# Kernel optimization log

Hardware: AMD Instinct MI355X
Metric: run time of the kernel (lower is better)

Reference implementation:

```python
"""Hybrid streaming-encoder residual block (1 layer).

Per layer:
  xn = RMSNorm(x)
  proj = xn @ w_in   (one combined projection; columns partitioned among the
                      MLA latent/rope columns, the FoX q/k/v/forget columns and
                      the two branch-gate blocks)
  branch A: multi-head latent attention (low-rank q and kv compression with
            RMSNorm, decoupled shared rotary key), block-causal chunk mask
  branch B: forgetting attention (FoX): softmax logits + cumulative log-forget
            bias, per-frame causal, no rotary
  each branch -> D_MODEL via its own projection; merged by per-channel sigmoid
  gates from xn; one output projection; residual add
  squared-ReLU MLP (pre-RMSNorm), residual add
Final RMSNorm.

Inputs: x (BATCH, SEQ, D_MODEL) float32 plus per-layer weights (leading DEPTH axis).
Output: (BATCH, SEQ, D_MODEL).
"""
import math
import jax, jax.numpy as jnp
from jax import lax

D_MODEL = 2048
BATCH = 4
SEQ = 8192
DEPTH = 1

CHUNK = 64
Q_BLOCK = 128

MLA_HEADS = 8
MLA_Q_LORA = 512
MLA_KV_LORA = 256
MLA_NOPE = 128
MLA_ROPE = 64
MLA_V = 128
ROPE_THETA = 10000.0

FOX_HEADS = 8
FOX_HEAD_DIM = 128

D_FF = 4 * D_MODEL

EPS = 1e-6

OFF_CQ = 0
OFF_CKV = OFF_CQ + MLA_Q_LORA
OFF_KR = OFF_CKV + MLA_KV_LORA
OFF_FQ = OFF_KR + MLA_ROPE
OFF_FK = OFF_FQ + FOX_HEADS * FOX_HEAD_DIM
OFF_FV = OFF_FK + FOX_HEADS * FOX_HEAD_DIM
OFF_FF = OFF_FV + FOX_HEADS * FOX_HEAD_DIM
OFF_G = OFF_FF + FOX_HEADS
D_IN = OFF_G + 2 * D_MODEL


def rmsnorm(x, g):
    xf = x.astype(jnp.float32)
    y = xf * lax.rsqrt(jnp.mean(xf * xf, axis=-1, keepdims=True) + EPS)
    return (y * g.astype(jnp.float32)).astype(x.dtype)


def rope_tables(seq_len):
    pos = jnp.arange(seq_len, dtype=jnp.float32)
    inv = 1.0 / (ROPE_THETA ** (jnp.arange(0, MLA_ROPE, 2, dtype=jnp.float32) / MLA_ROPE))
    ang = pos[:, None] * inv[None, :]
    return jnp.cos(ang), jnp.sin(ang)


def apply_rope(x, cos, sin):
    half = x.shape[-1] // 2
    x1, x2 = x[..., :half], x[..., half:]
    c = cos.astype(x.dtype)
    s = sin.astype(x.dtype)
    return jnp.concatenate([x1 * c - x2 * s, x1 * s + x2 * c], axis=-1)


def block_attention(q, k, v, scale, chunk_causal, cum=None):
    """Softmax attention swept over Q_BLOCK-query blocks.
    q: (B,H,S,Dq) k: (B,H,S,Dq) v: (B,H,S,Dv); cum: optional (B,H,S) cumulative
    log-forget values giving logit bias cum[t] - cum[s].
    chunk_causal=True: key chunk <= query chunk; else key pos <= query pos."""
    B, H, S, Dq = q.shape
    Dv = v.shape[-1]
    nb = S // Q_BLOCK
    qb = q.reshape(B, H, nb, Q_BLOCK, Dq).transpose(2, 0, 1, 3, 4)
    k_pos = jnp.arange(S)
    xs = (jnp.arange(nb), qb)
    if cum is not None:
        cb = cum.reshape(B, H, nb, Q_BLOCK).transpose(2, 0, 1, 3)
        xs = xs + (cb,)

    def one_block(args):
        i, q_blk = args[0], args[1]
        s = jnp.einsum('bhqd,bhkd->bhqk', q_blk, k,
                       preferred_element_type=jnp.float32) * scale
        q_pos = i * Q_BLOCK + jnp.arange(Q_BLOCK)
        if chunk_causal:
            mask = (k_pos // CHUNK)[None, :] <= (q_pos // CHUNK)[:, None]
        else:
            mask = k_pos[None, :] <= q_pos[:, None]
        if cum is not None:
            c_blk = args[2]
            s = s + c_blk[..., :, None] - cum[:, :, None, :]
        s = jnp.where(mask, s, -jnp.inf)
        p = jax.nn.softmax(s, axis=-1)
        return jnp.einsum('bhqk,bhkd->bhqd', p.astype(v.dtype), v)

    out = lax.map(one_block, xs)
    return out.transpose(1, 2, 0, 3, 4).reshape(B, H, S, Dv)


def mla_branch(proj, q_norm, w_uq, kv_norm, w_ukv, cos, sin):
    B, S, _ = proj.shape
    cq = rmsnorm(proj[..., OFF_CQ:OFF_CKV], q_norm)
    q = (cq @ w_uq).reshape(B, S, MLA_HEADS, MLA_NOPE + MLA_ROPE).transpose(0, 2, 1, 3)
    ckv = rmsnorm(proj[..., OFF_CKV:OFF_KR], kv_norm)
    kv = (ckv @ w_ukv).reshape(B, S, MLA_HEADS, MLA_NOPE + MLA_V).transpose(0, 2, 1, 3)
    k_nope, v = kv[..., :MLA_NOPE], kv[..., MLA_NOPE:]
    k_rope = apply_rope(proj[:, None, :, OFF_KR:OFF_FQ], cos, sin)
    q = jnp.concatenate([q[..., :MLA_NOPE], apply_rope(q[..., MLA_NOPE:], cos, sin)], axis=-1)
    k = jnp.concatenate(
        [k_nope, jnp.broadcast_to(k_rope, (B, MLA_HEADS, S, MLA_ROPE))], axis=-1)
    o = block_attention(q, k, v, 1.0 / math.sqrt(MLA_NOPE + MLA_ROPE), chunk_causal=True)
    return o.transpose(0, 2, 1, 3).reshape(B, S, MLA_HEADS * MLA_V)


def fox_branch(proj, f_bias):
    B, S, _ = proj.shape

    def heads(a):
        return a.reshape(B, S, FOX_HEADS, FOX_HEAD_DIM).transpose(0, 2, 1, 3)

    q = heads(proj[..., OFF_FQ:OFF_FK])
    k = heads(proj[..., OFF_FK:OFF_FV])
    v = heads(proj[..., OFF_FV:OFF_FF])
    logf = jax.nn.log_sigmoid((proj[..., OFF_FF:OFF_G] + f_bias).astype(jnp.float32))
    cum = jnp.cumsum(logf, axis=1).transpose(0, 2, 1)
    o = block_attention(q, k, v, 1.0 / math.sqrt(FOX_HEAD_DIM), chunk_causal=False, cum=cum)
    return o.transpose(0, 2, 1, 3).reshape(B, S, FOX_HEADS * FOX_HEAD_DIM)


def setup_inputs(seed: int = 0) -> dict:
    key = jax.random.key(seed)
    ks = jax.random.split(key, 20)
    f32 = jnp.float32

    def w(k, shape, fan_in):
        return jax.random.normal(k, shape, f32) * (fan_in ** -0.5)

    def gain(k, shape):
        return 1.0 + 0.02 * jax.random.normal(k, shape, f32)

    return {
        "x": jax.random.normal(ks[0], (BATCH, SEQ, D_MODEL), f32),
        "attn_norm": gain(ks[1], (DEPTH, D_MODEL)),
        "w_in": w(ks[2], (DEPTH, D_MODEL, D_IN), D_MODEL),
        "fox_f_bias": jax.random.uniform(ks[3], (DEPTH, FOX_HEADS), f32, 1.0, 6.0),
        "q_norm": gain(ks[4], (DEPTH, MLA_Q_LORA)),
        "w_uq": w(ks[5], (DEPTH, MLA_Q_LORA, MLA_HEADS * (MLA_NOPE + MLA_ROPE)), MLA_Q_LORA),
        "kv_norm": gain(ks[6], (DEPTH, MLA_KV_LORA)),
        "w_ukv": w(ks[7], (DEPTH, MLA_KV_LORA, MLA_HEADS * (MLA_NOPE + MLA_V)), MLA_KV_LORA),
        "w_mla_branch": w(ks[8], (DEPTH, MLA_HEADS * MLA_V, D_MODEL), MLA_HEADS * MLA_V),
        "w_fox_branch": w(ks[9], (DEPTH, FOX_HEADS * FOX_HEAD_DIM, D_MODEL), FOX_HEADS * FOX_HEAD_DIM),
        "w_out": w(ks[10], (DEPTH, D_MODEL, D_MODEL), D_MODEL),
        "mlp_norm": gain(ks[11], (DEPTH, D_MODEL)),
        "w_up": w(ks[12], (DEPTH, D_MODEL, D_FF), D_MODEL),
        "w_down": w(ks[13], (DEPTH, D_FF, D_MODEL), D_FF),
        "final_norm": gain(ks[14], (D_MODEL,)),
    }


def reference(x, attn_norm, w_in, fox_f_bias, q_norm, w_uq, kv_norm, w_ukv,
              w_mla_branch, w_fox_branch, w_out, mlp_norm, w_up, w_down, final_norm):
    S = x.shape[1]
    cos, sin = rope_tables(S)
    h = x
    for l in range(DEPTH):
        xn = rmsnorm(h, attn_norm[l])
        proj = xn @ w_in[l]
        y_mla = mla_branch(proj, q_norm[l], w_uq[l], kv_norm[l], w_ukv[l], cos, sin) @ w_mla_branch[l]
        y_fox = fox_branch(proj, fox_f_bias[l]) @ w_fox_branch[l]
        gates = jax.nn.sigmoid(proj[..., OFF_G:])
        g_mla, g_fox = gates[..., :D_MODEL], gates[..., D_MODEL:]
        h = h + (g_mla * y_mla + g_fox * y_fox) @ w_out[l]
        hn = rmsnorm(h, mlp_norm[l])
        u = jnp.square(jax.nn.relu(hn @ w_up[l]))
        h = h + u @ w_down[l]
    return rmsnorm(h, final_norm)
```

## Files before the change

### kernel.hip

```cpp
#include <hip/hip_runtime.h>
#include <hip/hip_bf16.h>
#include <hip/hip_cooperative_groups.h>
#include <cstdio>
#include <cstdint>
namespace cg = cooperative_groups;

#ifndef MK_MULTI
#define MK_MULTI 0
#endif

#ifndef OWN_GEMM
#define OWN_GEMM 1
#endif
#ifndef OWN_ATT
#define OWN_ATT 1
#endif
#ifndef OWN_ROWS
#define OWN_ROWS 1
#endif
constexpr int BATCH = 4, SEQ = 8192, DMODEL = 2048, MROWS = BATCH * SEQ, DIN = 8008, NPROJ = 8192, DFF = 8192;
constexpr float EPS = 1e-6f;
enum { EM_PROJ = 0, EM_QUP, EM_KVUP, EM_BR1, EM_BR2, EM_OUT, EM_UP, EM_DOWN };
namespace pg8 {
#define PG8_LAS __attribute__((address_space(3)))
// ... 10 lines not shown
struct Unit { int pm, pn; };
struct Gemm { const bf16_t* A; const bf16_t* Bt; int M, N, K; };

struct StaticOrder {
    int nM, nN, nwg, G, c;
    __host__ __device__ void init(int M, int N, int G_, int c_) { nM = M / BM; nN = N / BM; nwg = nM * nN; G = G_; c = c_; }
    __host__ __device__ bool next(int i, Unit& u) const {
        const long L = (long)i * G + c; if (L >= nwg) return false;
        int wgid = (int)L; { const int q = nwg / NXCD, r = nwg % NXCD, xcd = wgid % NXCD, off = wgid / NXCD; wgid = (xcd < r ? xcd * (q + 1) : r * (q + 1) + (xcd - r) * q) + off; }
        const int nig = WGM * nN, gid = wgid / nig, fm = gid * WGM, gsz = (nM - fm) < WGM ? (nM - fm) : WGM;
        u.pm = fm + ((wgid % nig) % gsz); u.pn = (wgid % nig) / gsz; return true;
    }
    __device__ __forceinline__ void a_ready(const Unit&) const {}
    __device__ __forceinline__ void done(const Unit&) const {}
};

typedef float f32x2c_t __attribute__((ext_vector_type(2))); typedef __bf16 bf16x2c_t __attribute__((ext_vector_type(2)));
__device__ __forceinline__ unsigned cvt_pk_bf16(float lo, float hi) { f32x2c_t v = {lo, hi}; bf16x2c_t b = __builtin_convertvector(v, bf16x2c_t); return __builtin_bit_cast(unsigned, b); }
typedef float f32x2 __attribute__((ext_vector_type(2)));
typedef unsigned u32x2 __attribute__((ext_vector_type(2)));
__device__ __forceinline__ u32x4 pack8(f32x4 a, f32x4 b) { u32x4 w; w.x = cvt_pk_bf16(a[0], a[1]); w.y = cvt_pk_bf16(a[2], a[3]); w.z = cvt_pk_bf16(b[0], b[1]); w.w = cvt_pk_bf16(b[2], b[3]); return w; }
__device__ __forceinline__ void unpack8(u32x4 w, f32x4& a, f32x4& b) {
    a[0] = __uint_as_float(w.x << 16); a[1] = __uint_as_float(w.x & 0xffff0000u); a[2] = __uint_as_float(w.y << 16); a[3] = __uint_as_float(w.y & 0xffff0000u);
    b[0] = __uint_as_float(w.z << 16); b[1] = __uint_as_float(w.z & 0xffff0000u); b[2] = __uint_as_float(w.w << 16); b[3] = __uint_as_float(w.w & 0xffff0000u); }
__device__ __forceinline__ void rope8(f32x4& a, f32x4& b, const float* tab) {
    const f32x4 t0 = *(const f32x4*)tab, t1 = *(const f32x4*)(tab + 4);
    float x1, x2;
    x1 = a[0]; x2 = a[1]; a[0] = x1 * t0[0] - x2 * t0[1]; a[1] = x1 * t0[1] + x2 * t0[0];
    x1 = a[2]; x2 = a[3]; a[2] = x1 * t0[2] - x2 * t0[3]; a[3] = x1 * t0[3] + x2 * t0[2];
    x1 = b[0]; x2 = b[1]; b[0] = x1 * t1[0] - x2 * t1[1]; b[1] = x1 * t1[1] + x2 * t1[0];
    x1 = b[2]; x2 = b[3]; b[2] = x1 * t1[2] - x2 * t1[3]; b[3] = x1 * t1[3] + x2 * t1[2];
}
__device__ __forceinline__ void rope8v(f32x4& a, f32x4& b, const f32x4 t0, const f32x4 t1) {
    float x1, x2;
    x1 = a[0]; x2 = a[1]; a[0] = x1 * t0[0] - x2 * t0[1]; a[1] = x1 * t0[1] + x2 * t0[0];
    x1 = a[2]; x2 = a[3]; a[2] = x1 * t0[2] - x2 * t0[3]; a[3] = x1 * t0[3] + x2 * t0[2];
    x1 = b[0]; x2 = b[1]; b[0] = x1 * t1[0] - x2 * t1[1]; b[1] = x1 * t1[1] + x2 * t1[0];
    x1 = b[2]; x2 = b[3]; b[2] = x1 * t1[2] - x2 * t1[3]; b[3] = x1 * t1[3] + x2 * t1[2];
}
__device__ __forceinline__ float sigm(float v) { return __builtin_amdgcn_rcpf(1.f + __expf(-v)); }
__device__ __forceinline__ float sumsq8(f32x4 a, f32x4 b) { return (a[0] * a[0] + a[1] * a[1]) + (a[2] * a[2] + a[3] * a[3]) + (b[0] * b[0] + b[1] * b[1]) + (b[2] * b[2] + b[3] * b[3]); }
__device__ __forceinline__ void ssq_commit(float* p, float s, int fq) { s += __shfl_xor(s, 16); s += __shfl_xor(s, 32); if (fq == 0) *p = s; }
template <int NS> __device__ __forceinline__ float ssq_sum(const float* p) { float s = 0.f;
#pragma unroll
    for (int i = 0; i < NS / 4; ++i) { const f32x4 v = *(const f32x4*)(p + 4 * i); s += (v[0] + v[1]) + (v[2] + v[3]); } return s; }

template <int NS> __device__ __forceinline__ float ssq_sum_sh(const float* p, int fq) {
    float s;
    if (NS == 32) { const f32x4 a = *(const f32x4*)(p + 8 * fq), b = *(const f32x4*)(p + 8 * fq + 4); s = ((a[0] + a[1]) + (a[2] + a[3])) + ((b[0] + b[1]) + (b[2] + b[3])); }
    else if (NS == 8) { s = p[2 * fq] + p[2 * fq + 1]; }
    else { s = p[fq]; }
    s += __shfl_xor(s, 16); s += __shfl_xor(s, 32); return s;
}
struct Epi {
    static constexpr bool PERM = true, AFTER_DRAIN = false;
    int mode;
    bf16_t *CQ, *CKV, *KR, *FQKV, *GATES, *QM, *KN, *VM, *MIX, *TMP, *H1B, *U;
    float *FF, *SQ, *SKV, *SH1, *SH2, *OUT; const float* X; const float* ROPE; const float* GN; unsigned* PCNT; int fuse8;
    __device__ __forceinline__ void operator()(f32x4 (&acc)[2][2][4][2], const Unit& u, int wr, int wc, int fr, int fq) const {
        const int rowb = u.pm * BM + wr * 64 + fr, colb = u.pn * BM + wc * 32 + 8 * fq;
        constexpr size_t MR = (size_t)MROWS; (void)MR;
#define ROWOF(ai, m) ((size_t)(rowb + (ai) * HALF + (m) * 16))
        if (mode == EM_PROJ) {
            const int pn = u.pn;
#pragma unroll
            for (int ai = 0; ai < 2; ++ai)
#pragma unroll
                for (int m = 0; m < 4; ++m) { const size_t rw = ROWOF(ai, m); const int row = (int)rw;
                    if (pn < 3) { float ss = 0.f;
#pragma unroll
                        for (int bj = 0; bj < 2; ++bj) { const int col = colb + bj * HALF; const f32x4 v0 = acc[ai][bj][m][0], v1 = acc[ai][bj][m][1]; ss += sumsq8(v0, v1);
                            if (pn < 2) *(u32x4*)(CQ + rw * 512 + col) = pack8(v0, v1); else *(u32x4*)(CKV + rw * 256 + (col - 512)) = pack8(v0, v1); }
                        if (pn < 2) ssq_commit(SQ + rw * 8 + pn * 4 + wc, ss, fq); else ssq_commit(SKV + rw * 4 + wc, ss, fq);
                    } else if (pn == 3) {
                        const int lc = wc * 32 + 8 * fq;
                        if (lc < 64) { if (m == 0) {
                                f32x4 tb[4][2];
#pragma unroll
                                for (int mm = 0; mm < 4; ++mm) { const float* tp = ROPE + ((ROWOF(ai, mm) & (size_t)(SEQ - 1)) * 32 + (size_t)(lc >> 1)) * 2; tb[mm][0] = *(const f32x4*)tp; tb[mm][1] = *(const f32x4*)(tp + 4); }
#pragma unroll
                                for (int mm = 0; mm < 4; ++mm) { f32x4 v0 = acc[ai][0][mm][0], v1 = acc[ai][0][mm][1]; rope8v(v0, v1, tb[mm][0], tb[mm][1]); *(u32x4*)(KR + ROWOF(ai, mm) * 64 + lc) = pack8(v0, v1); } } }
                        else if (lc == 64) { *(f32x4*)(FF + rw * 8) = acc[ai][0][m][0]; *(f32x4*)(FF + rw * 8 + 4) = acc[ai][0][m][1]; }
                    } else if (pn < 16) {
                        const int t = (pn - 4) >> 2;
#pragma unroll
                        for (int bj = 0; bj < 2; ++bj) { const int col = colb + bj * HALF - 1024 - t * 1024; *(u32x4*)(FQKV + (size_t)t * MR * 1024 + rw * 1024 + col) = pack8(acc[ai][bj][m][0], acc[ai][bj][m][1]); }
                    } else {
#pragma unroll
                        for (int bj = 0; bj < 2; ++bj) { const int col = colb + bj * HALF - 4096; f32x4 v0 = acc[ai][bj][m][0], v1 = acc[ai][bj][m][1];
#pragma unroll
                            for (int i = 0; i < 4; ++i) { v0[i] = sigm(v0[i]); v1[i] = sigm(v1[i]); }
                            *(u32x4*)(GATES + rw * 4096 + col) = pack8(v0, v1); }
                    }
                }
        } else if (mode == EM_QUP || mode == EM_KVUP || mode == EM_UP) {
            float rsv[2][4];
#pragma unroll
            for (int ai = 0; ai < 2; ++ai)
#pragma unroll
                for (int m = 0; m < 4; ++m) { const size_t rw = ROWOF(ai, m);
                    rsv[ai][m] = mode == EM_QUP ? ssq_sum_sh<8>(SQ + rw * 8, fq) * (1.f / 512.f) : mode == EM_KVUP ? ssq_sum_sh<4>(SKV + rw * 4, fq) * (1.f / 256.f) : ssq_sum_sh<32>(SH1 + rw * 32, fq) * (1.f / 2048.f); }
#pragma unroll
            for (int ai = 0; ai < 2; ++ai)
#pragma unroll
                for (int m = 0; m < 4; ++m) rsv[ai][m] = rsqrtf(rsv[ai][m] + EPS);
            if (mode == EM_QUP) {
                const int g0 = (u.pn * 8 + wc) % 6, g1 = (u.pn * 8 + 4 + wc) % 6;
#pragma unroll
                for (int am = 0; am < 4; ++am) { const int ai = am >> 1, mb = (am & 1) * 2;
                    f32x4 tb[4][2][2];
#pragma unroll
                    for (int m = mb; m < mb + 2; ++m)
#pragma unroll
                        for (int bj = 0; bj < 2; ++bj) { const int g = bj ? g1 : g0;
                            if (g >= 4) { const float* tp = ROPE + ((ROWOF(ai, m) & (size_t)(SEQ - 1)) * 32 + (size_t)(((g - 4) * 32 + 8 * fq) >> 1)) * 2; tb[m][bj][0] = *(const f32x4*)tp; tb[m][bj][1] = *(const f32x4*)(tp + 4); } }
#pragma unroll
                    for (int m = mb; m < mb + 2; ++m) { const size_t rw = ROWOF(ai, m); const float rs = rsv[ai][m];
#pragma unroll
                        for (int bj = 0; bj < 2; ++bj) { const int col = colb + bj * HALF, g = bj ? g1 : g0; f32x4 v0 = acc[ai][bj][m][0] * rs, v1 = acc[ai][bj][m][1] * rs;
                            if (g >= 4) rope8v(v0, v1, tb[m][bj][0], tb[m][bj][1]);
                            *(u32x4*)(QM + rw * 1536 + col) = pack8(v0, v1); } }
                }
            } else if (mode == EM_KVUP) {
#pragma unroll
                for (int ai = 0; ai < 2; ++ai)
#pragma unroll
                    for (int m = 0; m < 4; ++m) { const size_t rw = ROWOF(ai, m); const float rs = rsv[ai][m];
#pragma unroll
                        for (int bj = 0; bj < 2; ++bj) { const int col = colb + bj * HALF; const f32x4 v0 = acc[ai][bj][m][0] * rs, v1 = acc[ai][bj][m][1] * rs;
                            if (u.pn < 4) *(u32x4*)(KN + rw * 1024 + col) = pack8(v0, v1); else *(u32x4*)(VM + rw * 1024 + (col - 1024)) = pack8(v0, v1); } }
            } else {
#pragma unroll
                for (int ai = 0; ai < 2; ++ai)
#pragma unroll
                    for (int m = 0; m < 4; ++m) { const size_t rw = ROWOF(ai, m); const float rs = rsv[ai][m];
#pragma unroll
                        for (int bj = 0; bj < 2; ++bj) { const int col = colb + bj * HALF; f32x4 v0 = acc[ai][bj][m][0], v1 = acc[ai][bj][m][1];
#pragma unroll
                            for (int i = 0; i < 4; ++i) { float a = fmaxf(v0[i], 0.f) * rs, b = fmaxf(v1[i], 0.f) * rs; v0[i] = a * a; v1[i] = b * b; }
                            *(u32x4*)(U + rw * 8192 + col) = pack8(v0, v1); } }
            }
        } else if (mode == EM_BR1) {
            u32x4 gt[2][4][2];
#pragma unroll
            for (int ai = 0; ai < 2; ++ai)
#pragma unroll
                for (int m = 0; m < 4; ++m)
#pragma unroll
                    for (int bj = 0; bj < 2; ++bj) gt[ai][m][bj] = *(const u32x4*)(GATES + ROWOF(ai, m) * 4096 + colb + bj * HALF);
#pragma unroll
            for (int ai = 0; ai < 2; ++ai)
#pragma unroll
                for (int m = 0; m < 4; ++m)
#pragma unroll
                    for (int bj = 0; bj < 2; ++bj) { f32x4 g0, g1; unpack8(gt[ai][m][bj], g0, g1);
                        *(u32x4*)(TMP + ROWOF(ai, m) * 2048 + colb + bj * HALF) = pack8(acc[ai][bj][m][0] * g0, acc[ai][bj][m][1] * g1); }
        } else if (mode == EM_BR2) {
#pragma unroll
            for (int ai = 0; ai < 2; ++ai) {
                u32x4 gt[4][2], tt[4][2];
#pragma unroll
                for (int m = 0; m < 4; ++m)
#pragma unroll
                    for (int bj = 0; bj < 2; ++bj) { gt[m][bj] = *(const u32x4*)(GATES + ROWOF(ai, m) * 4096 + 2048 + colb + bj * HALF); tt[m][bj] = *(const u32x4*)(TMP + ROWOF(ai, m) * 2048 + colb + bj * HALF); }
#pragma unroll
                for (int m = 0; m < 4; ++m)
#pragma unroll
                    for (int bj = 0; bj < 2; ++bj) { f32x4 g0, g1, t0, t1; unpack8(gt[m][bj], g0, g1); unpack8(tt[m][bj], t0, t1);
                        *(u32x4*)(MIX + ROWOF(ai, m) * 2048 + colb + bj * HALF) = pack8(t0 + acc[ai][bj][m][0] * g0, t1 + acc[ai][bj][m][1] * g1); }
            }
        } else if (mode == EM_DOWN && !fuse8) {
#pragma unroll
            for (int ai = 0; ai < 2; ++ai)
#pragma unroll
                for (int m = 0; m < 4; ++m) { const size_t rw = ROWOF(ai, m); float ss = 0.f;
#pragma unroll
                    for (int bj = 0; bj < 2; ++bj) { const size_t o = rw * 2048 + colb + bj * HALF; f32x4 r0, r1; unpack8(*(const u32x4*)(H1B + o), r0, r1); const f32x4 h0 = r0 + acc[ai][bj][m][0], h1 = r1 + acc[ai][bj][m][1];
                        *(f32x4*)(OUT + o) = h0; *(f32x4*)(OUT + o + 4) = h1; ss += sumsq8(h0, h1); }
                    ssq_commit(SH2 + rw * 32 + u.pn * 4 + wc, ss, fq); }
        } else if (mode == EM_OUT) {
            const float* RES = X;
#pragma unroll
            for (int ai = 0; ai < 2; ++ai) {
                f32x4 xin[4][2][2];
#pragma unroll
                for (int m = 0; m < 4; ++m)
#pragma unroll
                    for (int bj = 0; bj < 2; ++bj) { const size_t o = ROWOF(ai, m) * 2048 + colb + bj * HALF; xin[m][bj][0] = *(const f32x4*)(RES + o); xin[m][bj][1] = *(const f32x4*)(RES + o + 4); }
#pragma unroll
                for (int m = 0; m < 4; ++m) { const size_t rw = ROWOF(ai, m); float ss = 0.f;
#pragma unroll
                    for (int bj = 0; bj < 2; ++bj) { const size_t o = rw * 2048 + colb + bj * HALF; const f32x4 h0 = xin[m][bj][0] + acc[ai][bj][m][0], h1 = xin[m][bj][1] + acc[ai][bj][m][1];
                        *(u32x4*)(H1B + o) = pack8(h0, h1); ss += sumsq8(h0, h1); }
                    ssq_commit(SH1 + rw * 32 + u.pn * 4 + wc, ss, fq); }
            }
        } else {
#pragma unroll
            for (int ai = 0; ai < 2; ++ai) {
                u32x4 xin[4][2];
#pragma unroll
                for (int m = 0; m < 4; ++m)
#pragma unroll
                    for (int bj = 0; bj < 2; ++bj) xin[m][bj] = *(const u32x4*)(H1B + ROWOF(ai, m) * 2048 + colb + bj * HALF);
#pragma unroll
                for (int m = 0; m < 4; ++m) { float ss = 0.f;
#pragma unroll
                    for (int bj = 0; bj < 2; ++bj) { f32x4 r0, r1; unpack8(xin[m][bj], r0, r1); acc[ai][bj][m][0] += r0; acc[ai][bj][m][1] += r1; ss += sumsq8(acc[ai][bj][m][0], acc[ai][bj][m][1]); }
                    ssq_commit(SH2 + ROWOF(ai, m) * 32 + u.pn * 4 + wc, ss, fq); } }
            asm volatile("s_waitcnt vmcnt(0)" ::: "memory");
            unsigned* c = PCNT + 64 * u.pm;
            if (fr == 0 && fq == 0) __hip_atomic_fetch_add(c, 1u, __ATOMIC_RELAXED, __HIP_MEMORY_SCOPE_AGENT);
            { unsigned sp = 0u; while (__hip_atomic_load(c, __ATOMIC_RELAXED, __HIP_MEMORY_SCOPE_AGENT) < 64u) { __builtin_amdgcn_s_sleep(1); if (++sp > (1u << 24)) break; } }
            __builtin_amdgcn_fence(__ATOMIC_ACQUIRE, "agent"); asm volatile("s_waitcnt vmcnt(0)" ::: "memory");
            f32x4 gv[2][2];
#pragma unroll
            for (int bj = 0; bj < 2; ++bj) { gv[bj][0] = *(const f32x4*)(GN + colb + bj * HALF); gv[bj][1] = *(const f32x4*)(GN + colb + bj * HALF + 4); }
#pragma unroll
            for (int ai = 0; ai < 2; ++ai)
#pragma unroll
                for (int m = 0; m < 4; ++m) { const size_t rw = ROWOF(ai, m); const float rs = rsqrtf(ssq_sum_sh<32>(SH2 + rw * 32, fq) * (1.f / 2048.f) + EPS);
#pragma unroll
                    for (int bj = 0; bj < 2; ++bj) { const size_t o = rw * 2048 + colb + bj * HALF;
                        *(f32x4*)(OUT + o) = acc[ai][bj][m][0] * rs * gv[bj][0]; *(f32x4*)(OUT + o + 4) = acc[ai][bj][m][1] * rs * gv[bj][1]; } }
        }
#undef ROWOF
    }
};
template <class Epi, class Sched, bool ALIGN_EPI = false, bool SP2 = false>
__device__ __forceinline__ void gemm_phase(PG8_LAS unsigned char* lds, const Gemm g, const Sched& S, const Epi& E) {
    int tid_ = threadIdx.x; asm volatile("" : "+v"(tid_));
    const int tid = tid_, wid = __builtin_amdgcn_readfirstlane(tid >> 6), lane = tid & 63, wr = wid >> 2, wc = wid & 3, fr = lane & 15, fq = lane >> 4;
    const int K = g.K, nt = K / BK;
    unsigned voffA[2], voffB[2];
#pragma unroll
    for (int i = 0; i < 2; ++i) { int R, C; stage_rc(tid * 16 + i * 8192, R, C); const int Rb = Epi::PERM ? ((R & ~31) + perm32(R & 31)) : R;
        voffA[i] = (unsigned)(R * K + C) * 2u; voffB[i] = (unsigned)(Rb * K + C) * 2u; }
    const size_t kstep = (size_t)(BK * 2);
    const size_t hstep = (size_t)HALF * K * 2;
    const size_t tstep = 2 * hstep;
    const unsigned ldsw = (unsigned)wid * 1024u;
    const int aoff = lds_byte(wr * 64 + fr, fq * 8), boff = lds_byte(wc * 32 + fr, fq * 8);
#define PG8_SA(b, h) (((b) * 2 + (h)) * HTB)
#define PG8_SB(b, h) ((4 + (b) * 2 + (h)) * HTB)
#define PG8_STAGE(bufoff, gbase, voff) do { _Pragma("unroll") for (int _i = 0; _i < 2; ++_i) \
        __builtin_amdgcn_global_load_lds((const unsigned*)((const char*)(gbase) + (voff)[_i]), (PG8_LAS unsigned*)(lds + (bufoff) + ldsw + _i * 8192), 16, 0, 0); } while (0)
#define PG8_LDA(dst, b, h) do { _Pragma("unroll") for (int m = 0; m < 4; ++m) _Pragma("unroll") for (int k = 0; k < 2; ++k) dst[m][k] = *(const PG8_LAS bf16x8*)(lds + PG8_SA(b, h) + aoff + m * 2048 + k * 1024); } while (0)
#define PG8_LDB(dst, b, h) do { _Pragma("unroll") for (int n = 0; n < 2; ++n) _Pragma("unroll") for (int k = 0; k < 2; ++k) dst[n][k] = *(const PG8_LAS bf16x8*)(lds + PG8_SB(b, h) + boff + n * 2048 + k * 1024); } while (0)
#define PG8_MMA(ai, bj, At, Bt) do { __builtin_amdgcn_s_setprio(1); _Pragma("unroll") for (int m = 0; m < 4; ++m) _Pragma("unroll") for (int n = 0; n < 2; ++n) _Pragma("unroll") for (int k = 0; k < 2; ++k) \
        acc[ai][bj][m][n] = __builtin_amdgcn_mfma_f32_16x16x32_bf16(Bt[n][k], At[m][k], acc[ai][bj][m][n], 0, 0, 0); __builtin_amdgcn_s_setprio(0); } while (0)
#define PG8_WAIT_V(n) asm volatile("s_waitcnt vmcnt(" #n ")" ::: "memory")
#define PG8_WAIT_L(n) asm volatile("s_waitcnt lgkmcnt(" #n ")" ::: "memory")
#define PG8_BAR __builtin_amdgcn_s_barrier()
#define PG8_SCHED __builtin_amdgcn_sched_barrier(0)
    Unit cur, nxt; int ui = 0;
    if (!S.next(0, cur)) return;
    f32x4 acc[2][2][4][2];
#pragma unroll
    for (int a = 0; a < 2; ++a)
#pragma unroll
        for (int b = 0; b < 2; ++b)
#pragma unroll
            for (int m = 0; m < 4; ++m)
#pragma unroll
                for (int n = 0; n < 2; ++n) acc[a][b][m][n] = (f32x4){0.f, 0.f, 0.f, 0.f};
    bf16x8 At[4][2], B0[2][2], B1[2][2];
    const char* cA = (const char*)g.A + (size_t)cur.pm * tstep; const char* cB = (const char*)g.Bt + (size_t)cur.pn * tstep;
    S.a_ready(cur);
    if constexpr (SP2) {
        PG8_STAGE(PG8_SB(0, 0), cB, voffB); PG8_STAGE(PG8_SB(0, 1), cB + hstep, voffB); PG8_STAGE(PG8_SA(0, 0), cA, voffA); PG8_STAGE(PG8_SA(0, 1), cA + hstep, voffA);
        if (wr == 1) PG8_BAR;
        PG8_WAIT_V(2); PG8_BAR;
        PG8_STAGE(PG8_SB(1, 0), cB + kstep, voffB); PG8_STAGE(PG8_SA(1, 0), cA + kstep, voffA); PG8_STAGE(PG8_SB(1, 1), cB + hstep + kstep, voffB);
        PG8_WAIT_V(6); PG8_BAR;
// ... 185 lines not shown
#define ROWKV(p, k0, rr) ((p) + (size_t)((k0) + (rr)) * LDKV + sc)
#define VMW() asm volatile("s_waitcnt vmcnt(0)" ::: "memory")
#define VMWN(n) asm volatile("s_waitcnt vmcnt(%0)" :: "i"(n) : "memory")
#define SLOAD(R, k0) do { S.st_v0 = ld8(ROWKV((R).V, k0, sr)); S.st_v1 = ld8(ROWKV((R).V, k0, 32 + sr));              \
                          S.st_k0 = ld8(ROWKV((R).K, k0, sr)); S.st_k1 = ld8(ROWKV((R).K, k0, 32 + sr));              \
                          if (MODE == 1) S.st_kr = ld8((R).KR + (size_t)((k0) + (tid >> 3)) * 64 + (tid & 7) * 8);       \
                          if (MODE == 0) { if (tid < 64) S.st_b = (R).BIAS[(k0) + tid]; } } while (0)
#define SWRITE_K(bf) do { *(bf16x8*)(lds + OFF_K + (bf) * SHM_K + kws) = S.st_k0; *(bf16x8*)(lds + OFF_K + (bf) * SHM_K + kws + 32 * 256) = S.st_k1; \
                          if (MODE == 1) *(bf16x8*)(lds + OFF_KR + (bf) * SHM_KR + krws) = S.st_kr;                       \
                          if (MODE == 0) { if (tid < 64) ((float*)(lds + OFF_BIAS))[(bf) * 64 + tid] = S.st_b; } } while (0)
#define SWRITE_V(bf) do { *(bf16x8*)(lds + OFF_V + (bf) * SHM_V + vst0) = S.st_v0; *(bf16x8*)(lds + OFF_V + (bf) * SHM_V + vst1) = S.st_v1; } while (0)
#define SWRITE_KV(bf) do { SWRITE_V(bf); SWRITE_K(bf); } while (0)
#define QLOAD(R) do { _Pragma("unroll") for (int d0 = 0; d0 < 8; ++d0) S.qr[d0] = ld8((R).Q + (size_t)(wid * QBLK + r32) * Cfg<MODE>::QLD + d0 * 16 + hi * 8);   \
                      if (MODE == 1) { _Pragma("unroll") for (int d0 = 0; d0 < 4; ++d0) S.qr[(MODE ? 8 : 0) + d0] = ld8((R).Q + (size_t)(wid * QBLK + r32) * Cfg<MODE>::QLD + 128 + d0 * 16 + hi * 8); } } while (0)

template <int MODE>
__device__ __forceinline__ void attn_block_np(const BlockRef& cur, char* lds) {
    int tid_ = threadIdx.x; asm volatile("" : "+v"(tid_));
    const int tid = tid_, wid = __builtin_amdgcn_readfirstlane(tid >> 6), lane = tid & 63, r32 = lane & 31, hi = lane >> 5;
    const int NT = (cur.P0 + QB) / KVBLK;
    const int qlo = cur.P0 + wid * QBLK, qm = qlo + r32 - 4 * hi;
    float* ws = (float*)(lds + OFF_WS) + wid * 64; float* li_l = ws, * al_l = ws + 32;
    float m_reg = -1e30f, l_reg = 0; f32x16 o[4] = {};
    const int sr = tid >> 4, sc = (tid & 15) * 8, vst0 = v_st(sr, sc), vst1 = v_st(32 + sr, sc), kws = KSWZ(sr, sc * 2), krws = KSWZ((tid >> 3) & 31, ((tid >> 8) * 64 + (tid & 7) * 8) * 2);
    const int vb0 = (int)(uintptr_t)(lds + OFF_V) + v_rd_base(lane);
    Seam<MODE> S;
    QLOAD(cur);
    SLOAD(cur, 0); VMW(); SWRITE_KV(0);
    __syncthreads();
#define RESC(a) do { if (__any((a) < 1.f)) { if (hi == 0) al_l[r32] = (a); asm volatile("s_waitcnt lgkmcnt(0)" ::: "memory");              \
                     for (int d_ = 0; d_ < 4; ++d_) for (int r = 0; r < 16; ++r) o[d_][r] *= al_l[crow(r, hi)]; } } while (0)
#define KBASE(t) ((t) * KVBLK)
#define ACT(t) (MODE == 1 ? ((t) <= (qlo >> 6)) : (KBASE(t) <= qlo + QBLK - 1))
#define MASKT(P0_, P1_, t) do { if (MODE == 0) { const int kb_ = KBASE(t); if (kb_ + KVBLK - 1 > qlo) mask_tile(P0_, P1_, qm - kb_); } } while (0)
    f32x16 p0, p1; float mn, al; bf16x8 pa0, pa1, pa2, pa3;
#define STEP(t, KB) do {                                                                                                       \
        if ((t) + 1 < NT) { SLOAD(cur, KBASE((t) + 1)); }                                                                      \
        SBAR();                                                                                                                \
        if (ACT(t)) {                                                                                                          \
            qkt<KB, MODE>(p0, p1, lds, r32, hi, S.qr, true);                                                                   \
            MASKT(p0, p1, (t)); partialSM<MODE>(p0, p1, m_reg, mn, al); RESC(al);                                              \
            finishSM(p0, p1, al, l_reg, pa0, pa1, pa2, pa3); SBAR();                                                           \
            pv_tile<KB, false>(o, vb0, pa0, pa1, pa2, pa3, true);                                                              \
        }                                                                                                                      \
        SBAR();                                                                                                                \
        if ((t) + 1 < NT) { VMW(); SWRITE_KV((KB) ^ 1); }                                                                      \
        __syncthreads(); } while (0)
    for (int t = 0; t < NT; t += 2) { STEP(t, 0); STEP(t + 1, 1); }
    if (hi == 0) li_l[r32] = l_reg; asm volatile("s_waitcnt lgkmcnt(0)" ::: "memory");
    float rli[16];
#pragma unroll
    for (int r = 0; r < 16; ++r) rli[r] = __builtin_amdgcn_rcpf(li_l[crow(r, hi)]);
    bf16* Ow = cur.O + (size_t)(wid * QBLK) * LDO;
    { char* stg = lds + wid * 8192;
#pragma unroll
      for (int r = 0; r < 16; ++r) { const int orow = crow(r, hi);
#pragma unroll
          for (int d0 = 0; d0 < 4; ++d0) { const float v = o[d0][r] * rli[r];
              const float vn = __shfl_xor(v, 1);
              if ((r32 & 1) == 0) *(unsigned*)(stg + orow * 256 + (d0 * 32 + r32) * 2) = cvtpk(v, vn); } }
      asm volatile("s_waitcnt lgkmcnt(0)" ::: "memory");
#pragma unroll
      for (int i = 0; i < 8; ++i) { const int row = 4 * i + (lane >> 4), ch = lane & 15; const u32x4 w = *(const u32x4*)(stg + row * 256 + ch * 16);
          *(u32x4*)(Ow + (size_t)row * LDO + ch * 8) = w; } }
    __syncthreads();
#undef RESC
#undef KBASE
#undef ACT
#undef MASKT
#undef STEP
}
#if ATT_PIPE_FOX || ATT_PIPE_MLA
template <int MODE>
__device__ __forceinline__ void attn_prime(const BlockRef& cur, char* lds, Seam<MODE>& S) {
    int tid_ = threadIdx.x; asm volatile("" : "+v"(tid_));
    const int tid = tid_, wid = __builtin_amdgcn_readfirstlane(tid >> 6), lane = tid & 63, r32 = lane & 31, hi = lane >> 5;
    const int sr = tid >> 4, sc = (tid & 15) * 8, kws = KSWZ(sr, sc * 2), krws = KSWZ((tid >> 3) & 31, ((tid >> 8) * 64 + (tid & 7) * 8) * 2);
    QLOAD(cur);
    SLOAD(cur, 0); VMW(); SWRITE_K(0);
    __syncthreads();
}
template <int MODE>
__device__ __forceinline__ void attn_block(const BlockRef& cur, const BlockRef& nxt, char* lds, Seam<MODE>& S) {
    constexpr bool SK = (MODE == 1);
    int tid_ = threadIdx.x; asm volatile("" : "+v"(tid_));
    const int tid = tid_, wid = __builtin_amdgcn_readfirstlane(tid >> 6), lane = tid & 63, r32 = lane & 31, hi = lane >> 5;
    const int NT = (cur.P0 + QB) / KVBLK;
    const int qlo = cur.P0 + wid * QBLK, qm = qlo + r32 - 4 * hi;
    float* ws = (float*)(lds + OFF_WS) + wid * 64; float* li_l = ws, * al_l = ws + 32;
    float m_reg = -1e30f, l_reg = 0; f32x16 o[4] = {};
    const int sr = tid >> 4, sc = (tid & 15) * 8, vst0 = v_st(sr, sc), vst1 = v_st(32 + sr, sc), kws = KSWZ(sr, sc * 2), krws = KSWZ((tid >> 3) & 31, ((tid >> 8) * 64 + (tid & 7) * 8) * 2);
    const int vb0 = (int)(uintptr_t)(lds + OFF_V) + v_rd_base(lane);
#define RESC(a) do { if (__any((a) < 1.f)) { if (hi == 0) al_l[r32] = (a); asm volatile("s_waitcnt lgkmcnt(0)" ::: "memory");              \
                     for (int d_ = 0; d_ < 4; ++d_) for (int r = 0; r < 16; ++r) o[d_][r] *= al_l[crow(r, hi)]; } } while (0)
#define KBASE(t) ((t) * KVBLK)
#define ACT(t) (!SK || ((t) <= (qlo >> 6)))
#define MASKT(P0_, P1_, t) do { if (MODE == 0) { const int kb_ = KBASE(t); if (kb_ + KVBLK - 1 > qlo) mask_tile(P0_, P1_, qm - kb_); } } while (0)
    constexpr int NQL = Cfg<MODE>::NQ;
#define SEAM_K0() do { VMWN(NQL); SWRITE_K(0); SBAR(); } while (0)
    f32x16 pA0, pA1, pB0, pB1; float mnA, mnB, alA, alB; bf16x8 pa0, pa1, pa2, pa3;
    SWRITE_V(0); SBAR();
    if (NT > 1) SLOAD(cur, KBASE(1));
    SBAR(); qkt<0, MODE>(pA0, pA1, lds, r32, hi, S.qr, ACT(0));
    MASKT(pA0, pA1, 0); partialSM<MODE>(pA0, pA1, m_reg, mnA, alA);
    if (NT > 1) { VMW(); SWRITE_KV(1); }
    __syncthreads();
#define HALF_STEP(PX0, PX1, mnX, alX, PY0, PY1, alY, t, KB, VB, SB) do {                                                      \
        SBAR(); qkt<KB, MODE>(PX0, PX1, lds, r32, hi, S.qr, ACT(t));                                             \
        finishSM(PY0, PY1, alY, l_reg, pa0, pa1, pa2, pa3); SBAR();                                                           \
        if ((t) + 1 < NT) { SLOAD(cur, KBASE((t) + 1)); SBAR(); }                                               \
        pv_tile<VB, SK>(o, vb0, pa0, pa1, pa2, pa3, ACT((t) - 1)); MASKT(PX0, PX1, (t)); partialSM<MODE>(PX0, PX1, m_reg, mnX, alX);      \
        __syncthreads();                                                                                                      \
        if ((t) + 1 < NT) { VMW(); SWRITE_KV(SB); }                                                                          \
        RESC(alX); __syncthreads(); } while (0)
    for (int t = 1; t + 1 < NT; t += 2) {
        HALF_STEP(pB0, pB1, mnB, alB, pA0, pA1, alA, t, 1, 0, 0);
        HALF_STEP(pA0, pA1, mnA, alA, pB0, pB1, alB, t + 1, 0, 1, 1);
// ... 342 lines not shown
                (R).O = (bf16*)OF + rq_ * 1024 + h_ * 128; (R).KR = nullptr; (R).BIAS = BIASK + (size_t)grp_ * SEQ; } \
            else { (R).Q = (const bf16*)QM + rq_ * 1536 + h_ * 192; (R).K = (const bf16*)KN + rb_ * 1024 + h_ * 128; (R).V = (const bf16*)VM + rb_ * 1024 + h_ * 128; \
                (R).O = (bf16*)OM + rq_ * 1024 + h_ * 128; (R).KR = (const bf16*)KR + rb_ * 64; (R).BIAS = nullptr; } } while (0)
#define STREAM(MODE_) do { for (int e = owna.lr; e < npanA * 8; e += owna.nloc) { BlockRef cur; MKREF(cur, MODE_, e); att::attn_block_np<MODE_>(cur, (char*)lds); } } while (0)
#if ATT_PIPE_FOX || ATT_PIPE_MLA
#define STREAMP(MODE_) do { int e = owna.lr; if (e < npanA * 8) { BlockRef cur, nxt; MKREF(cur, MODE_, e); att::Seam<MODE_> S; att::attn_prime<MODE_>(cur, (char*)lds, S); \
            for (;;) { const int en = e + owna.nloc; const bool last = en >= npanA * 8; if (last) nxt = cur; else MKREF(nxt, MODE_, en); \
                att::attn_block<MODE_>(cur, nxt, (char*)lds, S); if (last) break; cur = nxt; e = en; } } } while (0)
#endif
#ifndef ATT_REPEAT
#define ATT_REPEAT 1
#endif
        for (int rep = 0; rep < ATT_REPEAT; ++rep) {
#ifndef NO_FOX
#if ATT_PIPE_FOX
        STREAMP(0);
#else
        STREAM(0);
#endif
#endif
#ifndef NO_MLA
#if ATT_PIPE_MLA
        STREAMP(1);
#else
        STREAM(1);
#endif
#endif
        }
#undef STREAM
#undef MKREF
    }
    SEAM(3);
    if (IN(4)) for (int rp_ = 0; rp_ < REP(4); ++rp_) {
        { pg8::Gemm g{OM, Wm_t, MROWS, 2048, 1024}; XOrder S; S.init(MROWS, 2048, own); E.mode = EM_BR1;
          pg8::gemm_phase<pg8::Epi, XOrder, true, true>(ldsL, g, S, E); }
        { pg8::Gemm g{OF, Wf_t, MROWS, 2048, 1024}; XOrder S; S.init(MROWS, 2048, own); E.mode = EM_BR2;
          pg8::gemm_phase<pg8::Epi, XOrder, true, true>(ldsL, g, S, E); }
    }
    SEAM(4);
    if (IN(5)) for (int rp_ = 0; rp_ < REP(5); ++rp_) { pg8::Gemm g{MIX, Wout_t, MROWS, 2048, 2048}; XOrder S; S.init(MROWS, 2048, own); E.mode = EM_OUT;
        pg8::gemm_phase<pg8::Epi, XOrder, true, true>(ldsL, g, S, E); }
    SEAM(5);
    if (IN(6)) for (int rp_ = 0; rp_ < REP(6); ++rp_) { pg8::Gemm g{H1B, Wup_t, MROWS, DFF, 2048}; XOrder S; S.init(MROWS, DFF, own); E.mode = EM_UP;
        pg8::gemm_phase<pg8::Epi, XOrder, true, true>(ldsL, g, S, E); }
    SEAM(6);
    if (IN(7)) { pg8::Gemm g{U, Wdown_t, MROWS, 2048, DFF}; XOrder S; S.init(MROWS, 2048, own); E.mode = EM_DOWN;
        pg8::gemm_phase<pg8::Epi, XOrder, true, true>(ldsL, g, S, E); }
    SEAM(7);
    if (IN(8) && !E.fuse8) {
        const float* gn = args.in[14]; Own ownr = own; if (!OWN_ROWS) { ownr.nx = 8; ownr.nloc = G / 8; ownr.xi = bx % 8; ownr.lr = bx / 8; } const int npan8 = own_npan(ownr, MROWS / 256);
        f32x4 gv[8];
#pragma unroll
        for (int j = 0; j < 8; ++j) gv[j] = ((const f32x4*)gn)[lane + 64 * j];
        for (int idx = ownr.lr * 8 + wave; idx < npan8 * 256; idx += ownr.nloc * 8) { const int m = own_panel(ownr, idx >> 8) * 256 + (idx & 255); f32x4* orow = (f32x4*)(out + (size_t)m * DMODEL) + lane; float sq = lane < 32 ? SH2[(size_t)m * 32 + lane] : 0.f; sq = wave_sum(sq); const float rs = rsqrtf(sq * (1.f / DMODEL) + EPS);
#pragma unroll
            for (int j = 0; j < 8; ++j) { f32x4 v = orow[64 * j]; orow[64 * j] = v * rs * gv[j]; } }
    }
#undef IN
#undef SEAM
}

extern "C" void kernel_launch(void* const* d_in, const int* in_sizes, int n_in, void* d_out, int out_size, void* d_ws, size_t ws_size, hipStream_t stream) {
    static int grid = 0;
    if (grid == 0) {
        if (n_in != 15 || in_sizes[0] != MROWS * DMODEL || out_size != MROWS * DMODEL || ws_size < WS_END) {
            fprintf(stderr, "kernel_launch: unexpected shapes (n_in %d, in0 %d, out %d, ws %zu < %zu)\n", n_in, n_in > 0 ? in_sizes[0] : -1, out_size, ws_size, (size_t)WS_END); grid = -1; return; }
        int dev = 0, cus = 0, per_cu = 0;
        (void)hipGetDevice(&dev); (void)hipDeviceGetAttribute(&cus, hipDeviceAttributeMultiprocessorCount, dev);
        if (hipFuncSetAttribute((const void*)fwd_megakernel, hipFuncAttributeMaxDynamicSharedMemorySize, LDS_TOTAL) != hipSuccess) { fprintf(stderr, "kernel_launch: hipFuncSetAttribute failed\n"); grid = -1; return; }
        if (hipOccupancyMaxActiveBlocksPerMultiprocessor(&per_cu, (const void*)fwd_megakernel, 512, LDS_TOTAL) != hipSuccess || per_cu < 1) { fprintf(stderr, "kernel_launch: occupancy query says %d\n", per_cu); per_cu = 1; }
        (void)hipGetLastError();
        if (cus <= 0) cus = 256;
        grid = cus;
    }
    if (grid < 0) return;
    Args a{};
    for (int i = 0; i < 15; ++i) a.in[i] = (const float*)d_in[i];
    a.out = (float*)d_out; a.ws = (unsigned char*)d_ws;
    (void)hipMemsetAsync((unsigned char*)d_ws + WS_BAR, 0, 512 * 1024 + 128 * 256, stream);
    int li = 0;
    for (int p = 0; p < 9; ) { int q = p; while (q < 8 && !((CUT_MASK >> q) & 1)) ++q;
        a.ph_lo = p; a.ph_hi = q + 1; a.li = li++;
        void* kargs[] = {&a};
        hipError_t e = hipLaunchCooperativeKernel((const void*)fwd_megakernel, dim3(grid), dim3(512), kargs, LDS_TOTAL, stream);
        if (e != hipSuccess) fprintf(stderr, "kernel_launch: cooperative launch failed: %s (grid %d)\n", hipGetErrorString(e), grid);
        p = q + 1; }
}
```

Baseline: 5.376 ms.

## Relayout row sum-of-squares partials for vectorized commit/read; drop LDS staging in attention output

Changes the layout of the per-row sum-of-squares partials (SH1/SH2) from row-major [row][32 slots] to a tile-blocked layout. Each lane can then commit 8 rows with two vector stores and later gather them with vector loads, replacing many scalar stores and shuffles in the OUT, DOWN and UP epilogues and the final norm. The attention output write also skips the LDS staging buffer and stores packed bf16 pairs straight to global memory. The direct stores are narrower and less coalesced than the staged 16-byte ones, so the attention tail could cost more than it saves.

```diff
diff --git a/kernel.hip b/kernel.hip
--- a/kernel.hip
+++ b/kernel.hip
@@ -86,6 +86,22 @@
     else { s = p[fq]; }
     s += __shfl_xor(s, 16); s += __shfl_xor(s, 32); return s;
 }
+__device__ __forceinline__ size_t sh_base(int pm, int s, int wr, int fr) { return ((((size_t)pm * 32 + s) * 2 + wr) * 16 + fr) * 8; }
+__device__ __forceinline__ void sh_commit8(float* SH, int pm, int s, int wr, int fr, int fq, float (&ss)[8]) {
+#pragma unroll
+    for (int k = 0; k < 8; ++k) { ss[k] += __shfl_xor(ss[k], 16); ss[k] += __shfl_xor(ss[k], 32); }
+    if (fq == 0) { float* p = SH + sh_base(pm, s, wr, fr); *(f32x4*)p = (f32x4){ss[0], ss[1], ss[2], ss[3]}; *(f32x4*)(p + 4) = (f32x4){ss[4], ss[5], ss[6], ss[7]}; }
+}
+__device__ __forceinline__ void sh_sum8(const float* SH, int pm, int wr, int fr, int fq, float (&o8)[8]) {
+    f32x4 a = {0.f, 0.f, 0.f, 0.f}, b = {0.f, 0.f, 0.f, 0.f};
+#pragma unroll
+    for (int j = 0; j < 8; ++j) { const float* p = SH + sh_base(pm, 8 * fq + j, wr, fr); a += *(const f32x4*)p; b += *(const f32x4*)(p + 4);
+        if ((j & 1) == 1) asm volatile("" : "+v"(a), "+v"(b) :: "memory"); }
+#pragma unroll
+    for (int k = 0; k < 4; ++k) { o8[k] = a[k]; o8[4 + k] = b[k]; }
+#pragma unroll
+    for (int k = 0; k < 8; ++k) { o8[k] += __shfl_xor(o8[k], 16); o8[k] += __shfl_xor(o8[k], 32); }
+}
 struct Epi {
     static constexpr bool PERM = true, AFTER_DRAIN = false;
     int mode;
@@ -129,11 +145,15 @@
                 }
         } else if (mode == EM_QUP || mode == EM_KVUP || mode == EM_UP) {
             float rsv[2][4];
-#pragma unroll
-            for (int ai = 0; ai < 2; ++ai)
-#pragma unroll
-                for (int m = 0; m < 4; ++m) { const size_t rw = ROWOF(ai, m);
-                    rsv[ai][m] = mode == EM_QUP ? ssq_sum_sh<8>(SQ + rw * 8, fq) * (1.f / 512.f) : mode == EM_KVUP ? ssq_sum_sh<4>(SKV + rw * 4, fq) * (1.f / 256.f) : ssq_sum_sh<32>(SH1 + rw * 32, fq) * (1.f / 2048.f); }
+            if (mode == EM_UP) { float t8[8]; sh_sum8(SH1, u.pm, wr, fr, fq, t8);
+#pragma unroll
+                for (int k = 0; k < 8; ++k) rsv[k >> 2][k & 3] = t8[k] * (1.f / 2048.f); }
+            else {
+#pragma unroll
+                for (int ai = 0; ai < 2; ++ai)
+#pragma unroll
+                    for (int m = 0; m < 4; ++m) { const size_t rw = ROWOF(ai, m);
+                        rsv[ai][m] = mode == EM_QUP ? ssq_sum_sh<8>(SQ + rw * 8, fq) * (1.f / 512.f) : ssq_sum_sh<4>(SKV + rw * 4, fq) * (1.f / 256.f); } }
 #pragma unroll
             for (int ai = 0; ai < 2; ++ai)
 #pragma unroll
@@ -211,8 +231,8 @@
 #pragma unroll
                     for (int bj = 0; bj < 2; ++bj) { const size_t o = rw * 2048 + colb + bj * HALF; f32x4 r0, r1; unpack8(*(const u32x4*)(H1B + o), r0, r1); const f32x4 h0 = r0 + acc[ai][bj][m][0], h1 = r1 + acc[ai][bj][m][1];
                         *(f32x4*)(OUT + o) = h0; *(f32x4*)(OUT + o + 4) = h1; ss += sumsq8(h0, h1); }
-                    ssq_commit(SH2 + rw * 32 + u.pn * 4 + wc, ss, fq); }
-        } else if (mode == EM_OUT) {
+                    ss += __shfl_xor(ss, 16); ss += __shfl_xor(ss, 32); if (fq == 0) SH2[sh_base(u.pm, u.pn * 4 + wc, wr, fr) + ai * 4 + m] = ss; }
+        } else if (mode == EM_OUT) { float ss8[8];
             const float* RES = X;
 #pragma unroll
             for (int ai = 0; ai < 2; ++ai) {
@@ -226,33 +246,37 @@
 #pragma unroll
                     for (int bj = 0; bj < 2; ++bj) { const size_t o = rw * 2048 + colb + bj * HALF; const f32x4 h0 = xin[m][bj][0] + acc[ai][bj][m][0], h1 = xin[m][bj][1] + acc[ai][bj][m][1];
                         *(u32x4*)(H1B + o) = pack8(h0, h1); ss += sumsq8(h0, h1); }
-                    ssq_commit(SH1 + rw * 32 + u.pn * 4 + wc, ss, fq); }
+                    ss8[ai * 4 + m] = ss; }
             }
-        } else {
-#pragma unroll
-            for (int ai = 0; ai < 2; ++ai) {
-                u32x4 xin[4][2];
-#pragma unroll
-                for (int m = 0; m < 4; ++m)
-#pragma unroll
-                    for (int bj = 0; bj < 2; ++bj) xin[m][bj] = *(const u32x4*)(H1B + ROWOF(ai, m) * 2048 + colb + bj * HALF);
-#pragma unroll
-                for (int m = 0; m < 4; ++m) { float ss = 0.f;
-#pragma unroll
-                    for (int bj = 0; bj < 2; ++bj) { f32x4 r0, r1; unpack8(xin[m][bj], r0, r1); acc[ai][bj][m][0] += r0; acc[ai][bj][m][1] += r1; ss += sumsq8(acc[ai][bj][m][0], acc[ai][bj][m][1]); }
-                    ssq_commit(SH2 + ROWOF(ai, m) * 32 + u.pn * 4 + wc, ss, fq); } }
+            sh_commit8(SH1, u.pm, u.pn * 4 + wc, wr, fr, fq, ss8);
+        } else { float ss8[8];
+#pragma unroll
+            for (int am = 0; am < 4; ++am) { const int ai = am >> 1, mb = (am & 1) * 2;
+                u32x4 xin[2][2];
+#pragma unroll
+                for (int m2 = 0; m2 < 2; ++m2)
+#pragma unroll
+                    for (int bj = 0; bj < 2; ++bj) xin[m2][bj] = *(const u32x4*)(H1B + ROWOF(ai, mb + m2) * 2048 + colb + bj * HALF);
+#pragma unroll
+                for (int m2 = 0; m2 < 2; ++m2) { const int m = mb + m2; float ss = 0.f;
+#pragma unroll
+                    for (int bj = 0; bj < 2; ++bj) { f32x4 r0, r1; unpack8(xin[m2][bj], r0, r1); acc[ai][bj][m][0] += r0; acc[ai][bj][m][1] += r1; ss += sumsq8(acc[ai][bj][m][0], acc[ai][bj][m][1]); }
+                    ss8[ai * 4 + m] = ss; }
+                asm volatile("" ::: "memory"); }
+            sh_commit8(SH2, u.pm, u.pn * 4 + wc, wr, fr, fq, ss8);
             asm volatile("s_waitcnt vmcnt(0)" ::: "memory");
             unsigned* c = PCNT + 64 * u.pm;
             if (fr == 0 && fq == 0) __hip_atomic_fetch_add(c, 1u, __ATOMIC_RELAXED, __HIP_MEMORY_SCOPE_AGENT);
             { unsigned sp = 0u; while (__hip_atomic_load(c, __ATOMIC_RELAXED, __HIP_MEMORY_SCOPE_AGENT) < 64u) { __builtin_amdgcn_s_sleep(1); if (++sp > (1u << 24)) break; } }
             __builtin_amdgcn_fence(__ATOMIC_ACQUIRE, "agent"); asm volatile("s_waitcnt vmcnt(0)" ::: "memory");
+            float t8[8]; sh_sum8(SH2, u.pm, wr, fr, fq, t8);
             f32x4 gv[2][2];
 #pragma unroll
             for (int bj = 0; bj < 2; ++bj) { gv[bj][0] = *(const f32x4*)(GN + colb + bj * HALF); gv[bj][1] = *(const f32x4*)(GN + colb + bj * HALF + 4); }
 #pragma unroll
             for (int ai = 0; ai < 2; ++ai)
 #pragma unroll
-                for (int m = 0; m < 4; ++m) { const size_t rw = ROWOF(ai, m); const float rs = rsqrtf(ssq_sum_sh<32>(SH2 + rw * 32, fq) * (1.f / 2048.f) + EPS);
+                for (int m = 0; m < 4; ++m) { const size_t rw = ROWOF(ai, m); const float rs = rsqrtf(t8[ai * 4 + m] * (1.f / 2048.f) + EPS);
 #pragma unroll
                     for (int bj = 0; bj < 2; ++bj) { const size_t o = rw * 2048 + colb + bj * HALF;
                         *(f32x4*)(OUT + o) = acc[ai][bj][m][0] * rs * gv[bj][0]; *(f32x4*)(OUT + o + 4) = acc[ai][bj][m][1] * rs * gv[bj][1]; } }
@@ -544,17 +568,12 @@
 #pragma unroll
     for (int r = 0; r < 16; ++r) rli[r] = __builtin_amdgcn_rcpf(li_l[crow(r, hi)]);
     bf16* Ow = cur.O + (size_t)(wid * QBLK) * LDO;
-    { char* stg = lds + wid * 8192;
-#pragma unroll
-      for (int r = 0; r < 16; ++r) { const int orow = crow(r, hi);
-#pragma unroll
-          for (int d0 = 0; d0 < 4; ++d0) { const float v = o[d0][r] * rli[r];
-              const float vn = __shfl_xor(v, 1);
-              if ((r32 & 1) == 0) *(unsigned*)(stg + orow * 256 + (d0 * 32 + r32) * 2) = cvtpk(v, vn); } }
-      asm volatile("s_waitcnt lgkmcnt(0)" ::: "memory");
-#pragma unroll
-      for (int i = 0; i < 8; ++i) { const int row = 4 * i + (lane >> 4), ch = lane & 15; const u32x4 w = *(const u32x4*)(stg + row * 256 + ch * 16);
-          *(u32x4*)(Ow + (size_t)row * LDO + ch * 8) = w; } }
+#pragma unroll
+    for (int r = 0; r < 16; ++r) { const int orow = crow(r, hi);
+#pragma unroll
+        for (int d0 = 0; d0 < 4; ++d0) { const float v = o[d0][r] * rli[r];
+            const float vn = __shfl_xor(v, 1);
+            if ((r32 & 1) == 0) *(unsigned*)(Ow + (size_t)orow * LDO + d0 * 32 + r32) = cvtpk(v, vn); } }
     __syncthreads();
 #undef RESC
 #undef KBASE
@@ -1003,7 +1022,7 @@
         f32x4 gv[8];
 #pragma unroll
         for (int j = 0; j < 8; ++j) gv[j] = ((const f32x4*)gn)[lane + 64 * j];
-        for (int idx = ownr.lr * 8 + wave; idx < npan8 * 256; idx += ownr.nloc * 8) { const int m = own_panel(ownr, idx >> 8) * 256 + (idx & 255); f32x4* orow = (f32x4*)(out + (size_t)m * DMODEL) + lane; float sq = lane < 32 ? SH2[(size_t)m * 32 + lane] : 0.f; sq = wave_sum(sq); const float rs = rsqrtf(sq * (1.f / DMODEL) + EPS);
+        for (int idx = ownr.lr * 8 + wave; idx < npan8 * 256; idx += ownr.nloc * 8) { const int m = own_panel(ownr, idx >> 8) * 256 + (idx & 255); f32x4* orow = (f32x4*)(out + (size_t)m * DMODEL) + lane; const int r_ = m & 255; float sq = lane < 32 ? SH2[((((size_t)(m >> 8) * 32 + lane) * 2 + ((r_ >> 6) & 1)) * 16 + (r_ & 15)) * 8 + (r_ >> 7) * 4 + ((r_ >> 4) & 3)] : 0.f; sq = wave_sum(sq); const float rs = rsqrtf(sq * (1.f / DMODEL) + EPS);
 #pragma unroll
             for (int j = 0; j < 8; ++j) { f32x4 v = orow[64 * j]; orow[64 * j] = v * rs * gv[j]; } }
     }
```

Measured after the change: 5.279 ms. Within noise of the previous version (-1.8%).
